# Kernel optimization log

Hardware: AMD Instinct MI355X
Metric: run time of the kernel (lower is better)

## Reference

```python
import jax
import jax.numpy as jnp
from jax import lax
import numpy as np

D_MODEL = 1024
BATCH = 16
SEQ = 256
DEPTH = 1
DEC_BATCH = 4
DEC_SEQ = 2048

GRID_W = 64
CHUNK = 64
RET_HEADS = 4
RET_DK = 128
RET_DV = 256
DN_HEADS = 4
DN_DK = 128
DN_DV = 256
CONV_WIDTH = 3
ROPE_BASE = 10000.0
EPS = 1e-6
D_FF = (((8 * D_MODEL + 2) // 3) + 255) // 256 * 256
RET_QK = RET_HEADS * RET_DK
RET_VW = RET_HEADS * RET_DV
DN_QK = DN_HEADS * DN_DK
DN_VW = DN_HEADS * DN_DV
DN_CONV_CH = 2 * DN_QK + DN_VW
IN_WIDTHS = (RET_QK, RET_QK, RET_VW, RET_VW, DN_QK, DN_QK, DN_VW, DN_VW, 2 * DN_HEADS, 2 * DN_HEADS, D_MODEL, D_MODEL)
IN_COLS = 2 * RET_QK + 2 * RET_VW + 2 * DN_QK + 2 * DN_VW + 4 * DN_HEADS + 2 * D_MODEL


def _split_cols(t, widths):
    idx, acc = [], 0
    for w in widths[:-1]:
        acc += w
        idx.append(acc)
    return jnp.split(t, idx, axis=-1)


def _rmsnorm(x, w):
    xf = x.astype(jnp.float32)
    y = xf * lax.rsqrt(jnp.mean(xf * xf, axis=-1, keepdims=True) + EPS)
    return (y * w.astype(jnp.float32)).astype(x.dtype)


def _l2norm(x):
    xf = x.astype(jnp.float32)
    return xf * lax.rsqrt(jnp.sum(xf * xf, axis=-1, keepdims=True) + EPS)


def _flip(t):
    return t[:, ::-1]


def _to_chunks(t):
    B, L = t.shape[:2]
    t = t.reshape((B, L // CHUNK, CHUNK) + t.shape[2:])
    perm = (1, 0, 3, 2) + tuple(range(4, t.ndim))
    return jnp.transpose(t, perm)


def _from_chunks(t):
    n, B, H, C, d = t.shape
    return jnp.transpose(t, (1, 0, 3, 2, 4)).reshape(B, n * C, H, d)


def _grid_rope(L):
    rows = L // GRID_W
    row_idx = jnp.repeat(jnp.arange(rows, dtype=jnp.float32), GRID_W)
    col_idx = (jnp.arange(L) % GRID_W).astype(jnp.float32)
    n_freq = RET_DK // 4
    freqs = ROPE_BASE ** (-jnp.arange(n_freq, dtype=jnp.float32) / n_freq)
    ang = jnp.concatenate([row_idx[:, None] * freqs, col_idx[:, None] * freqs], axis=-1)
    return jnp.cos(ang), jnp.sin(ang)


def _apply_rope(x, cos, sin):
    xp = x.astype(jnp.float32).reshape(x.shape[:-1] + (x.shape[-1] // 2, 2))
    x0, x1 = xp[..., 0], xp[..., 1]
    c, s = cos[None, :, None, :], sin[None, :, None, :]
    out = jnp.stack([x0 * c - x1 * s, x0 * s + x1 * c], axis=-1)
    return out.reshape(x.shape).astype(x.dtype)


def _short_conv(x, w):
    C = x.shape[-1]
    pad = CONV_WIDTH // 2
    return lax.conv_general_dilated(x, w[:, None, :].astype(x.dtype), window_strides=(1,), padding=[(pad, pad)], dimension_numbers=('NWC', 'WIO', 'NWC'), feature_group_count=C)


def _retention_chunked(q, k, v, log_gamma, s0):
    qc, kc, vc = (_to_chunks(t.astype(jnp.float32)) for t in (q, k, v))
    pos = jnp.arange(CHUNK, dtype=jnp.float32)
    diff = pos[:, None] - pos[None, :]
    lower = diff >= 0
    lg = log_gamma.astype(jnp.float32)[:, None, None]
    intra = jnp.where(lower, jnp.exp(lg * jnp.where(lower, diff, 0.0)), 0.0)
    q_dec = jnp.exp(lg[:, :, 0] * (pos + 1.0))
    k_dec = jnp.exp(lg[:, :, 0] * (CHUNK - 1.0 - pos))
    c_dec = jnp.exp(lg[:, 0, 0] * CHUNK)

    def step(S, inp):
        qi, ki, vi = inp
        scores = jnp.einsum('bhid,bhjd->bhij', qi, ki) * intra
        o = jnp.einsum('bhij,bhjv->bhiv', scores, vi) + jnp.einsum('bhid,bhdv->bhiv', qi, S) * q_dec[..., None]
        S = S * c_dec[:, None, None] + jnp.einsum('bhjd,bhjv->bhdv', ki * k_dec[..., None], vi)
        return S, o

    S, oc = lax.scan(step, s0.astype(jnp.float32), (qc, kc, vc))
    return _from_chunks(oc), S


def _gated_delta_chunked(q, k, v, beta, log_alpha, s0):
    qc, kc, vc = (_to_chunks(t.astype(jnp.float32)) for t in (q, k, v))
    bc, ac = _to_chunks(beta.astype(jnp.float32)), _to_chunks(log_alpha.astype(jnp.float32))
    tril = jnp.tril(jnp.ones((CHUNK, CHUNK), dtype=bool))
    strict = jnp.tril(jnp.ones((CHUNK, CHUNK), dtype=bool), -1)
    eye = jnp.eye(CHUNK, dtype=jnp.float32)

    def step(S, inp):
        qi, ki, vi, bi, ai = inp
        g = jnp.cumsum(ai, axis=-1)
        decay = jnp.exp(jnp.where(tril, g[..., :, None] - g[..., None, :], -jnp.inf))
        kb = ki * bi[..., None]
        a_mat = eye + jnp.where(strict, jnp.einsum('bhid,bhjd->bhij', kb, ki) * decay, 0.0)
        u = lax.linalg.triangular_solve(a_mat, vi * bi[..., None], left_side=True, lower=True, unit_diagonal=True)
        w = lax.linalg.triangular_solve(a_mat, kb * jnp.exp(g)[..., None], left_side=True, lower=True, unit_diagonal=True)
        v_new = u - jnp.einsum('bhcd,bhdv->bhcv', w, S)
        scores = jnp.einsum('bhid,bhjd->bhij', qi, ki) * decay
        o = jnp.einsum('bhcd,bhdv->bhcv', qi * jnp.exp(g)[..., None], S) + jnp.einsum('bhij,bhjv->bhiv', scores, v_new)
        g_last = g[..., -1:]
        S = S * jnp.exp(g_last)[..., None] + jnp.einsum('bhcd,bhcv->bhdv', ki * jnp.exp(g_last - g)[..., None], v_new)
        return S, o

    S, oc = lax.scan(step, s0.astype(jnp.float32), (qc, kc, vc, bc, ac))
    return _from_chunks(oc), S


def _token_mixers(h, p, s_ret0, s_dn0, rope):
    B, L, _ = h.shape
    proj = h @ p['w_in']
    r_q, r_k, r_v, r_g, d_q, d_k, d_v, d_z, d_b, d_a, g_r, g_d = _split_cols(proj, IN_WIDTHS)

    rq = r_q.reshape(B, L, RET_HEADS, RET_DK) * (RET_DK ** -0.5)
    rk = r_k.reshape(B, L, RET_HEADS, RET_DK)
    rv = r_v.reshape(B, L, RET_HEADS, RET_DV)
    if rope is not None:
        rq = _apply_rope(rq, rope[0], rope[1])
        rk = _apply_rope(rk, rope[0], rope[1])
    log_gamma = jax.nn.log_sigmoid(p['ret_decay_logit'].astype(jnp.float32))
    o_f, sr_f = _retention_chunked(rq, rk, rv, log_gamma[0], s_ret0[:, 0])
    o_b, sr_b = _retention_chunked(_flip(rq), _flip(rk), _flip(rv), log_gamma[1], s_ret0[:, 1])
    o_r = o_f + _flip(o_b)
    mu = jnp.mean(o_r, axis=-1, keepdims=True)
    var = jnp.mean(jnp.square(o_r - mu), axis=-1, keepdims=True)
    o_r = (o_r - mu) * lax.rsqrt(var + EPS) * p['ret_gn_w'].astype(jnp.float32).reshape(RET_HEADS, RET_DV)
    y_r = (jax.nn.silu(r_g) * o_r.reshape(B, L, RET_VW).astype(h.dtype)) @ p['w_ret_o']

    qkv = jax.nn.silu(_short_conv(jnp.concatenate([d_q, d_k, d_v], axis=-1), p['conv_w']))
    dq, dk, dv = _split_cols(qkv, (DN_QK, DN_QK, DN_VW))
    dq = _l2norm(dq.reshape(B, L, DN_HEADS, DN_DK)) * (DN_DK ** -0.5)
    dk = _l2norm(dk.reshape(B, L, DN_HEADS, DN_DK))
    dv = dv.reshape(B, L, DN_HEADS, DN_DV)
    beta = jax.nn.sigmoid(d_b.astype(jnp.float32)).reshape(B, L, 2, DN_HEADS)
    log_alpha = -jnp.exp(p['dn_a_log'].astype(jnp.float32)) * jax.nn.softplus(d_a.astype(jnp.float32).reshape(B, L, 2, DN_HEADS) + p['dn_dt_bias'].astype(jnp.float32))
    od_f, sd_f = _gated_delta_chunked(dq, dk, dv, beta[:, :, 0], log_alpha[:, :, 0], s_dn0[:, 0])
    od_b, sd_b = _gated_delta_chunked(_flip(dq), _flip(dk), _flip(dv), _flip(beta[:, :, 1]), _flip(log_alpha[:, :, 1]), s_dn0[:, 1])
    o_d = od_f + _flip(od_b)
    o_d = o_d * lax.rsqrt(jnp.mean(o_d * o_d, axis=-1, keepdims=True) + EPS) * p['dn_norm_w'].astype(jnp.float32)
    o_d = o_d * jax.nn.silu(d_z.astype(jnp.float32).reshape(B, L, DN_HEADS, DN_DV))
    y_d = o_d.reshape(B, L, DN_VW).astype(h.dtype) @ p['w_dn_o']

    merged = jax.nn.sigmoid(g_r) * y_r + jax.nn.sigmoid(g_d) * y_d
    out = merged @ p['w_out']
    return out, jnp.stack([sr_f, sr_b], axis=1), jnp.stack([sd_f, sd_b], axis=1)


def _layer(x, cond, s_ret0, s_dn0, rope, p):
    mod = (jax.nn.silu(cond) @ p['w_mod'] + p['b_mod'])[:, None, :]
    sh1, sc1, g1, sh2, sc2, g2 = jnp.split(mod, 6, axis=-1)
    nw = p['norm_w']
    h = _rmsnorm(x, nw[0]) * (1 + sc1) + sh1
    m, s_ret, s_dn = _token_mixers(h, p, s_ret0, s_dn0, rope)
    x = x + g1 * _rmsnorm(m, nw[1])
    h = _rmsnorm(x, nw[2]) * (1 + sc2) + sh2
    gate, up = jnp.split(h @ p['w_ffn_in'], 2, axis=-1)
    f = (jax.nn.silu(gate) * up) @ p['w_ffn_out']
    x = x + g2 * _rmsnorm(f, nw[3])
    return x, s_ret, s_dn


def setup_inputs(seed: int = 0) -> dict:
    key = jax.random.key(seed)
    ks = jax.random.split(key, 24)
    f32 = jnp.float32

    def nrm(k, shape, scale):
        return jax.random.normal(k, shape, f32) * scale

    heads_exp = 5.0 + jnp.arange(RET_HEADS, dtype=f32)
    ret_logit0 = jnp.log(jnp.exp2(heads_exp) - 1.0)
    dt = jnp.exp(jax.random.uniform(ks[12], (DEPTH, 2, DN_HEADS), f32, np.log(1e-3), np.log(1e-1)))
    return {
        'x_prompt': nrm(ks[0], (BATCH, SEQ, D_MODEL), 1.0),
        'x_sample': nrm(ks[1], (DEC_BATCH, DEC_SEQ, D_MODEL), 1.0),
        'c': nrm(ks[2], (DEC_BATCH, D_MODEL), 1.0),
        'state_ret': nrm(ks[3], (DEC_BATCH, DEPTH, 2, RET_HEADS, RET_DK, RET_DV), 0.1),
        'state_dn': nrm(ks[4], (DEC_BATCH, DEPTH, 2, DN_HEADS, DN_DK, DN_DV), 0.1),
        'c_ctx': nrm(ks[5], (D_MODEL,), 1.0),
        'w_mod': nrm(ks[6], (DEPTH, D_MODEL, 6 * D_MODEL), 0.5 * D_MODEL ** -0.5),
        'b_mod': nrm(ks[7], (DEPTH, 6 * D_MODEL), 0.02),
        'norm_w': 1.0 + nrm(ks[8], (DEPTH, 4, D_MODEL), 0.02),
        'w_in': nrm(ks[9], (DEPTH, D_MODEL, IN_COLS), D_MODEL ** -0.5),
        'conv_w': nrm(ks[10], (DEPTH, CONV_WIDTH, DN_CONV_CH), CONV_WIDTH ** -0.5),
        'ret_decay_logit': ret_logit0 + nrm(ks[11], (DEPTH, 2, RET_HEADS), 0.1),
        'ret_gn_w': 1.0 + nrm(ks[13], (DEPTH, RET_VW), 0.02),
        'dn_a_log': jnp.log(jax.random.uniform(ks[14], (DEPTH, 2, DN_HEADS), f32, 1.0, 16.0)),
        'dn_dt_bias': dt + jnp.log(-jnp.expm1(-dt)),
        'dn_norm_w': 1.0 + nrm(ks[15], (DEPTH, DN_DV), 0.02),
        'w_ret_o': nrm(ks[16], (DEPTH, RET_VW, D_MODEL), RET_VW ** -0.5),
        'w_dn_o': nrm(ks[17], (DEPTH, DN_VW, D_MODEL), DN_VW ** -0.5),
        'w_out': nrm(ks[18], (DEPTH, D_MODEL, D_MODEL), D_MODEL ** -0.5),
        'w_ffn_in': nrm(ks[19], (DEPTH, D_MODEL, 2 * D_FF), D_MODEL ** -0.5),
        'w_ffn_out': nrm(ks[20], (DEPTH, D_FF, D_MODEL), D_FF ** -0.5),
    }


def reference(x_prompt, x_sample, c, state_ret, state_dn, c_ctx, w_mod, b_mod, norm_w, w_in, conv_w, ret_decay_logit, ret_gn_w, dn_a_log, dn_dt_bias, dn_norm_w, w_ret_o, w_dn_o, w_out, w_ffn_in, w_ffn_out):
    rope = _grid_rope(x_sample.shape[1])
    ctx_cond = c_ctx[None, :]
    n_ctx = x_prompt.shape[0]
    zero_ret = jnp.zeros((n_ctx, 2, RET_HEADS, RET_DK, RET_DV), jnp.float32)
# ... rest of the reference not shown
```

## Files before the change

### kernel.hip

```cpp
#include <hip/hip_runtime.h>
#include <hip/hip_cooperative_groups.h>
#include <cstdio>
#include <cstdint>
namespace cg = cooperative_groups;

#define LAS __attribute__((address_space(3)))
typedef unsigned short bf16_t;
typedef short bf16x8 __attribute__((ext_vector_type(8)));
typedef float f32x4 __attribute__((ext_vector_type(4)));
typedef float f32x2 __attribute__((ext_vector_type(2)));
typedef unsigned u32x4 __attribute__((ext_vector_type(4)));
typedef unsigned u32x2 __attribute__((ext_vector_type(2)));

constexpr int D = 1024, MCTX = 4096, MLAT = 8192, MTOT = 12288, LCTX = 256, LLAT = 2048, NCTX = 16, NLAT = 4;
constexpr int NH = 4, DK = 128, DV = 256, DFF = 2816, INC = 8208;
constexpr float EPS = 1e-6f;
constexpr float QSCALE = 0.08838834764831845f;
constexpr int NTHREADS = 512, NWAVES = 8;
constexpr int LDS_BYTES = 135168;
constexpr int Q_RQ = 0, Q_RK = 512, Q_RV = 1024, Q_DQ = 2048, Q_DK = 2560, Q_DV = 3072, LDQ = 4096;
constexpr int G_RG = 0, G_DZ = 1024, G_GR = 2048, G_GD = 3072, LDG = 4096;
constexpr int C_RQ = 0, C_RG = 2048, C_DQ = 3072, C_DZ = 5120, C_DB = 6144, C_GR = 6160;

constexpr size_t MiB = 1u << 20;
constexpr size_t WS_MOD = 0;
constexpr size_t WS_ROPE = 128 * 1024;
constexpr size_t WS_BAR = 1152 * 1024;
constexpr size_t WS_BA = 1280 * 1024;
constexpr size_t WS_WQKV = 2 * MiB;
constexpr size_t WS_WGATE = 10 * MiB;
constexpr size_t WS_WRO = 18 * MiB, WS_WDO = 20 * MiB, WS_WOUT = 22 * MiB;
constexpr size_t WS_H = 24 * MiB;
constexpr size_t WS_QKV = 48 * MiB;
constexpr size_t WS_MATS_DN = 144 * MiB;
constexpr size_t WS_MATS_RT = 170 * MiB;
constexpr size_t WS_KB = 182 * MiB;
constexpr size_t WS_HALO = 194 * MiB;
constexpr size_t WS_O = 196 * MiB;
constexpr size_t WS_END = 244 * MiB;
constexpr size_t WS_AR = 144 * MiB, WS_AD = 168 * MiB, WS_MERGED = 144 * MiB;
constexpr size_t WS_WF1 = 144 * MiB, WS_WF2 = 155 * MiB;

struct Params {
  const float* in[21];
  float* out;
  unsigned char* ws;
};
enum { I_XP = 0, I_XS, I_C, I_SRET, I_SDN, I_CCTX, I_WMOD, I_BMOD, I_NORMW, I_WIN, I_CONVW, I_DECAY, I_GNW, I_ALOG, I_DTB, I_DNW, I_WRO, I_WDO, I_WOUT, I_WF1, I_WF2 };

__device__ __forceinline__ float bf2f(unsigned short b) { return __uint_as_float((unsigned)b << 16); }
__device__ __forceinline__ unsigned f2bf(float f) { unsigned u = __float_as_uint(f); return (u + 0x7fffu + ((u >> 16) & 1u)) >> 16; }
__device__ __forceinline__ unsigned pk2(float lo, float hi) { return f2bf(lo) | (f2bf(hi) << 16); }
__device__ __forceinline__ unsigned cvt_pk_bf16(float lo, float hi) { unsigned r; asm volatile("v_cvt_pk_bf16_f32 %0, %1, %2" : "=v"(r) : "v"(lo), "v"(hi)); return r; }
__device__ __forceinline__ float lo_bf(unsigned w) { return __uint_as_float(w << 16); }
__device__ __forceinline__ float hi_bf(unsigned w) { return __uint_as_float(w & 0xffff0000u); }
__device__ __forceinline__ float siluf(float x) { return x / (1.f + __expf(-x)); }
__device__ __forceinline__ float sigmf(float x) { return 1.f / (1.f + __expf(-x)); }
__device__ __forceinline__ float softplusf(float x) { return x > 20.f ? x : log1pf(expf(x)); }
__device__ __forceinline__ float wave_sum(float v) {
#pragma unroll
  for (int o = 1; o < 64; o <<= 1) v += __shfl_xor(v, o);
  return v;
}
__device__ __forceinline__ int lane_id() { return (int)__builtin_amdgcn_mbcnt_hi(~0u, __builtin_amdgcn_mbcnt_lo(~0u, 0u)); }
__device__ __forceinline__ int cond_of_row(int m) { return m < MCTX ? 0 : 1 + (m - MCTX) / LLAT; }
__device__ __forceinline__ const float* xrow(const Params& p, int m) { return m < MCTX ? p.in[I_XP] + (size_t)m * D : p.in[I_XS] + (size_t)(m - MCTX) * D; }


__device__ __forceinline__ int lane_id();
#define XB_TMO      128
#define XB_XCNT(j)  (256  + 64 * (j))
#define XB_XSUB(j)  (1280 + 64 * (j))
#define XB_XGEN(j)  (2304 + 64 * (j))
#define XB_TOP      3328
#define XB_TOPGEN   3392
#define XCD_BAR_WORDS 3456
#define XB_SPIN_CAP (1u << 18)
__device__ __forceinline__ unsigned xb_ld(unsigned* p)              { return __hip_atomic_load(p, __ATOMIC_RELAXED, __HIP_MEMORY_SCOPE_AGENT); }
__device__ __forceinline__ unsigned xb_add(unsigned* p, unsigned v) { return __hip_atomic_fetch_add(p, v, __ATOMIC_RELAXED, __HIP_MEMORY_SCOPE_AGENT); }
__device__ __forceinline__ unsigned xb_xcc_id() { return (unsigned)__builtin_amdgcn_s_getreg((3 << 11) | 20) & 0xFu; }
#define XB_SPIN(cond, bar) do { unsigned _sp = 0; while (cond) { __builtin_amdgcn_s_sleep(1); \
    if ((++_sp & 255u) == 0u) { if (xb_ld(&(bar)[XB_TMO])) break; if (_sp > XB_SPIN_CAP) { atomicAdd(&(bar)[XB_TMO], 1u); break; } } } } while (0)
struct XcdBarrier { unsigned* bar; unsigned x; volatile LAS unsigned* st; };
__device__ __forceinline__ XcdBarrier xcd_barrier_post(unsigned* bar, volatile LAS unsigned* st) {
  XcdBarrier b; b.bar = bar; b.x = xb_xcc_id(); b.st = st;
  if (threadIdx.x == 0) (void)xb_add(&bar[XB_XCNT(b.x)], 1u);
  return b;
}
__device__ __forceinline__ void xcd_barrier_complete(unsigned* bar, unsigned x, unsigned& nloc, unsigned& nx) {
  const unsigned G = gridDim.x * gridDim.y * gridDim.z;
  unsigned sum, cnt, mine, sp = 0u;
  for (;;) {
    sum = 0u; cnt = 0u; mine = 0u;
#pragma unroll
    for (unsigned j = 0; j < 16; ++j) { const unsigned c = xb_ld(&bar[XB_XCNT(j)]); sum += c; cnt += (c > 0u) ? 1u : 0u; mine = (j == x) ? c : mine; }
    if (sum == G) break;
    __builtin_amdgcn_s_sleep(1);
    if ((++sp & 255u) == 0u) { if (xb_ld(&bar[XB_TMO])) break; if (sp > XB_SPIN_CAP) { atomicAdd(&bar[XB_TMO], 1u); break; } }
  }
  nloc = mine > 0u ? mine : 1u; nx = cnt > 0u ? cnt : 1u;
}
__device__ __forceinline__ void xcd_barrier(const XcdBarrier& b, const int wave) {
  asm volatile("s_waitcnt vmcnt(0)" ::: "memory");
  __syncthreads();
  if (wave == 0 && lane_id() == 0) {
    unsigned* bar = b.bar;
    __builtin_amdgcn_s_waitcnt(0);
    unsigned nloc = b.st[0], nx = b.st[1];
    if (nloc == 0u) { xcd_barrier_complete(bar, b.x, nloc, nx); b.st[0] = nloc; b.st[1] = nx; }
    const unsigned old = xb_add(&bar[XB_XSUB(b.x)], 1u);
    const unsigned gen = old / nloc;
    if (old + 1u == (gen + 1u) * nloc) {
      __builtin_amdgcn_fence(__ATOMIC_RELEASE, "agent");
      asm volatile("s_waitcnt vmcnt(0)" ::: "memory");
      const unsigned og = xb_add(&bar[XB_TOP], 1u);
      const unsigned tg = og / nx;
      if (og + 1u == (tg + 1u) * nx) xb_add(&bar[XB_TOPGEN], 1u);
      else XB_SPIN(xb_ld(&bar[XB_TOPGEN]) == tg, bar);
      __builtin_amdgcn_fence(__ATOMIC_ACQUIRE, "agent");
      xb_add(&bar[XB_XGEN(b.x)], 1u);
      asm volatile("s_waitcnt vmcnt(0)" ::: "memory");
    } else {
      XB_SPIN(xb_ld(&bar[XB_XGEN(b.x)]) == gen, bar);
      __builtin_amdgcn_fence(__ATOMIC_ACQUIRE, "agent");
      asm volatile("s_waitcnt vmcnt(0)" ::: "memory");
    }
  }
  __syncthreads();
}

namespace pg8 {
constexpr int BM = 256, BK = 64, HALF = 128, HTB = HALF * BK * 2, STAGE_BYTES = 8 * HTB, NXCD = 8, WGM = 8;
__host__ __device__ __forceinline__ int lds_byte(int r, int c) { const int st = (r >> 4) * 2 + (c >> 5), rr = r & 15, cc = c & 31, ob = rr * 64 + cc * 2; return st * 1024 + (ob ^ (((ob >> 9) & 1) << 5)); }
__host__ __device__ __forceinline__ void stage_rc(int b, int& R, int& C) { const int st = b / 1024, sb = b % 1024, swz = sb ^ (((sb >> 9) & 1) << 5); R = (st >> 1) * 16 + swz / 64; C = (st & 1) * 32 + (swz % 64) / 2; }
__host__ __device__ __forceinline__ int perm32(int rho) { const int n = rho >> 4, i = rho & 15; return 8 * (i >> 2) + 4 * n + (i & 3); }
struct Unit { int pm, pn; };
struct Gemm { const bf16_t* A; const bf16_t* Bt; int M, N, K; };
struct StaticOrder {
  int nM, nN, nwg, G, c;
  __host__ __device__ void init(int M, int N, int G_, int c_) { nM = M / BM; nN = N / BM; nwg = nM * nN; G = G_; c = c_; }
// ... 342 lines not shown
      LAS float* scond = (LAS float*)lds;
      LAS float* red = scond + 5 * D;
      for (int i = tid; i < 5 * D; i += NTHREADS) { const int c = i >> 10, k = i & 1023; scond[i] = siluf(c == 0 ? p.in[I_CCTX][k] : p.in[I_C][(c - 1) * D + k]); }
      __syncthreads();
      for (int it = bid; it < 6 * D / 32; it += G) {
        const int col = it * 32 + (lane & 31), rpar = lane >> 5;
        float acc[5] = {0.f, 0.f, 0.f, 0.f, 0.f};
        const float* wm = p.in[I_WMOD] + (size_t)(128 * wave + rpar) * 6 * D + col;
#pragma unroll 16
        for (int i = 0; i < 64; ++i) { const float wv = wm[(size_t)(2 * i) * 6 * D]; const int k = 128 * wave + 2 * i + rpar;
#pragma unroll
          for (int c = 0; c < 5; ++c) acc[c] += scond[c * D + k] * wv; }
#pragma unroll
        for (int c = 0; c < 5; ++c) { acc[c] += __shfl_xor(acc[c], 32); if (lane < 32) red[(wave * 5 + c) * 32 + lane] = acc[c]; }
        __syncthreads();
        if (tid < 160) { const int c = tid >> 5, n = tid & 31; float s = 0.f;
#pragma unroll
          for (int ww = 0; ww < 8; ++ww) s += red[(ww * 5 + c) * 32 + n];
          MOD[c * 6 * D + it * 32 + n] = s + p.in[I_BMOD][it * 32 + n]; }
        __syncthreads();
      }
    }
    for (int i = bid * NTHREADS + tid; i < LLAT * 64; i += G * NTHREADS) { const int l = i >> 6, pr = i & 63;
      const float freq = powf(10000.f, -(float)(pr & 31) / 32.f); const float ang = (pr < 32 ? (float)(l >> 6) : (float)(l & 63)) * freq;
      ROPE[i] = (f32x2){cosf(ang), sinf(ang)}; }
    if (bid == 0 && tid < 8) DECLG[tid] = -softplusf(-p.in[I_DECAY][tid]);
  }
  GRID_BARRIER();

  {
    PHASE_TID();
    LAS float* wba = (LAS float*)lds;
    for (int i = tid; i < D * 16; i += NTHREADS) wba[(i & 15) * 1028 + (i >> 4)] = p.in[I_WIN][(size_t)(i >> 4) * INC + C_DB + (i & 15)];
    __syncthreads();
    const float* nw = p.in[I_NORMW];
    for (int m = gw; m < MTOT; m += ngw) {
      const float* xr = xrow(p, m); const float* md = MOD + (size_t)cond_of_row(m) * 6 * D;
      f32x4 x4[4], w4[4], sc4[4], sh4[4]; float s = 0.f;
#pragma unroll
      for (int j = 0; j < 4; ++j) { const int c0 = 4 * lane + 256 * j; x4[j] = *(const f32x4*)(xr + c0); w4[j] = *(const f32x4*)(nw + c0); sc4[j] = *(const f32x4*)(md + D + c0); sh4[j] = *(const f32x4*)(md + c0); }
#pragma unroll
      for (int j = 0; j < 4; ++j) s += (x4[j].x * x4[j].x + x4[j].y * x4[j].y) + (x4[j].z * x4[j].z + x4[j].w * x4[j].w);
      const float r = rsqrtf(wave_sum(s) * (1.f / D) + EPS);
      float dots[16];
#pragma unroll
      for (int n = 0; n < 16; ++n) dots[n] = 0.f;
#pragma unroll
      for (int j = 0; j < 4; ++j) { const int c0 = 4 * lane + 256 * j;
        const f32x4 h = x4[j] * r * w4[j] * (sc4[j] + 1.f) + sh4[j];
        u32x2 o; o.x = pk2(h.x, h.y); o.y = pk2(h.z, h.w);
        *(u32x2*)(HB + (size_t)m * D + c0) = o;
#pragma unroll
        for (int n = 0; n < 16; ++n) { const f32x4 wv = *(const LAS f32x4*)(wba + n * 1028 + c0); dots[n] += (h.x * wv.x + h.y * wv.y) + (h.z * wv.z + h.w * wv.w); }
        __builtin_amdgcn_sched_barrier(0);
      }
#pragma unroll
      for (int n = 0; n < 16; ++n) dots[n] = wave_sum(dots[n]);
      if (lane < 8) {
        float db = dots[0], da = dots[8];
#pragma unroll
        for (int n = 1; n < 8; ++n) { db = lane == n ? dots[n] : db; da = lane == n ? dots[8 + n] : da; }
        BA[(size_t)m * 16 + lane] = sigmf(db);
        BA[(size_t)m * 16 + 8 + lane] = -expf(p.in[I_ALOG][lane]) * softplusf(da + p.in[I_DTB][lane]);
      }
    }
  }
  GRID_BARRIER();

  {
    pg8::Gemm g{HB, WQKV, MTOT, 4096, D}; pg8::StaticOrder S; S.init(MTOT, 4096, G, bid);
    pg8::EpiQKV E{QKV, LDQ, HALO};
    pg8::gemm_phase<pg8::EpiQKV, pg8::StaticOrder, true, true>(lds, g, S, E, wave);
  }
  GRID_BARRIER();

  {
    PHASE_TID();
    constexpr int PI_RQ = 0, PI_RK = 16384, PI_DQ = 32768, PI_DK = 49152;
    constexpr int PM_QKR = 65536, PM_QKD = PM_QKR + 17408, PM_KKD = PM_QKD + 17408;
    constexpr int PV = PM_KKD + 17408;
    constexpr int PL_F = 0, PL_B = 17408, PT_F = 34816, PT_B = 52224;
    const int w = wave;
    const float* cw = p.in[I_CONVW];
    for (int item = bid; item < 768; item += G) {
      int lane_o = lane_id(); asm volatile("" : "+v"(lane_o));
      const int lane = lane_o, tid = (wave << 6) | lane, r32 = lane & 31, hl = lane >> 5;
      const int gc = item >> 2, h = item & 3, row0 = gc * 64; const bool lat = row0 >= MCTX;
      const int L = lat ? LLAT : LCTX, t0 = lat ? ((row0 - MCTX) & (LLAT - 1)) : (row0 & (LCTX - 1));
      const float lgf = DECLG[h], lgb = DECLG[4 + h];
      __syncthreads();
      const int s1row = tid >> 3; const size_t s1m = (size_t)row0 + s1row;
      u32x4 qraw[2], kraw[2];
#pragma unroll
      for (int c = 0; c < 2; ++c) { const int ch = (tid & 7) * 2 + c;
        qraw[c] = *(const u32x4*)(QKV + s1m * LDQ + Q_RQ + h * DK + ch * 8); kraw[c] = *(const u32x4*)(QKV + s1m * LDQ + Q_RK + h * DK + ch * 8); }
      const int ach = tid & 15;
      u32x4 rawa[2][2][3];
#pragma unroll
      for (int ps = 0; ps < 2; ++ps)
#pragma unroll
        for (int wh = 0; wh < 2; ++wh)
#pragma unroll
          for (int wd = 0; wd < 3; ++wd) { const int row = (tid >> 4) + 32 * ps, rr = row + wd - 1, t = t0 + rr; const int dch = wh * 512 + h * DK + ach * 8;
            u32x4 x = (u32x4){0u, 0u, 0u, 0u};
            if (t >= 0 && t < L) {
              if (rr < 0) x = *(const u32x4*)(HALO + ((size_t)(gc - 1) * 2 + 1) * 2048 + dch);
              else if (rr > 63) x = *(const u32x4*)(HALO + ((size_t)(gc + 1) * 2 + 0) * 2048 + dch);
              else x = *(const u32x4*)(QKV + (size_t)(row0 + rr) * LDQ + Q_DQ + dch); }
            rawa[ps][wh][wd] = x; }
      u32x4 rawb[4][3];
#pragma unroll
      for (int n = 0; n < 4; ++n)
#pragma unroll
        for (int wd = 0; wd < 3; ++wd) { const int idx = tid + 512 * n, row = idx >> 5, ch = idx & 31, rr = row + wd - 1, t = t0 + rr; const int dch = 1024 + h * DV + ch * 8;
          u32x4 x = (u32x4){0u, 0u, 0u, 0u};
          if (t >= 0 && t < L) {
            if (rr < 0) x = *(const u32x4*)(HALO + ((size_t)(gc - 1) * 2 + 1) * 2048 + dch);
            else if (rr > 63) x = *(const u32x4*)(HALO + ((size_t)(gc + 1) * 2 + 0) * 2048 + dch);
            else x = *(const u32x4*)(QKV + (size_t)(row0 + rr) * LDQ + Q_DQ + dch); }
          rawb[n][wd] = x; }
      float ba4[4] = {0.f, 0.f, 0.f, 0.f};
      if (tid < 64) { const float* ba = BA + (size_t)(row0 + tid) * 16; ba4[0] = ba[h]; ba4[1] = ba[4 + h]; ba4[2] = ba[8 + h]; ba4[3] = ba[12 + h]; }
      asm volatile("s_waitcnt vmcnt(0)" ::: "memory");
      __syncthreads();
      {
        const int row = s1row; const size_t m = s1m;
        const float kfs = __expf(lgf * (float)(63 - row)), kbs = __expf(lgb * (float)row);
#pragma unroll
        for (int c = 0; c < 2; ++c) { const int ch = (tid & 7) * 2 + c;
          bf16_t* qp = QKV + m * LDQ + Q_RQ + h * DK + ch * 8; bf16_t* kp = QKV + m * LDQ + Q_RK + h * DK + ch * 8;
          const u32x4 qw = qraw[c], kw = kraw[c];
          float q[8] = {lo_bf(qw.x), hi_bf(qw.x), lo_bf(qw.y), hi_bf(qw.y), lo_bf(qw.z), hi_bf(qw.z), lo_bf(qw.w), hi_bf(qw.w)};
          float k[8] = {lo_bf(kw.x), hi_bf(kw.x), lo_bf(kw.y), hi_bf(kw.y), lo_bf(kw.z), hi_bf(kw.z), lo_bf(kw.w), hi_bf(kw.w)};
#pragma unroll
          for (int e = 0; e < 8; ++e) q[e] *= QSCALE;
          if (lat) {
#pragma unroll
            for (int e = 0; e < 4; ++e) { const f32x2 cs = ROPE[(t0 + row) * 64 + ch * 4 + e];
              const float a = q[2 * e] * cs.x - q[2 * e + 1] * cs.y, b = q[2 * e] * cs.y + q[2 * e + 1] * cs.x; q[2 * e] = a; q[2 * e + 1] = b;
              const float c2 = k[2 * e] * cs.x - k[2 * e + 1] * cs.y, d2 = k[2 * e] * cs.y + k[2 * e + 1] * cs.x; k[2 * e] = c2; k[2 * e + 1] = d2; }
          }
          u32x4 o; o.x = pk2(q[0], q[1]); o.y = pk2(q[2], q[3]); o.z = pk2(q[4], q[5]); o.w = pk2(q[6], q[7]);
          *(u32x4*)qp = o; *(LAS u32x4*)(lds + PI_RQ + off_b(row, ch)) = o;
          o.x = pk2(k[0], k[1]); o.y = pk2(k[2], k[3]); o.z = pk2(k[4], k[5]); o.w = pk2(k[6], k[7]);
          *(LAS u32x4*)(lds + PI_RK + off_b(row, ch)) = o;
          o.x = pk2(k[0] * kfs, k[1] * kfs); o.y = pk2(k[2] * kfs, k[3] * kfs); o.z = pk2(k[4] * kfs, k[5] * kfs); o.w = pk2(k[6] * kfs, k[7] * kfs);
          *(u32x4*)kp = o;
          o.x = pk2(k[0] * kbs, k[1] * kbs); o.y = pk2(k[2] * kbs, k[3] * kbs); o.z = pk2(k[4] * kbs, k[5] * kbs); o.w = pk2(k[6] * kbs, k[7] * kbs);
          *(u32x4*)(KBUF + m * 512 + h * DK + ch * 8) = o;
        }
      }
      {
        const int ch = ach;
#pragma unroll
        for (int ps = 0; ps < 2; ++ps)
#pragma unroll
          for (int wh = 0; wh < 2; ++wh) { const int row = (tid >> 4) + 32 * ps; const int dch = wh * 512 + h * DK + ch * 8;
            float a[8] = {0.f, 0.f, 0.f, 0.f, 0.f, 0.f, 0.f, 0.f};
#pragma unroll
            for (int wd = 0; wd < 3; ++wd) { const u32x4 x = rawa[ps][wh][wd]; const f32x4 w0 = *(const f32x4*)(cw + wd * 2048 + dch), w1 = *(const f32x4*)(cw + wd * 2048 + dch + 4);
              a[0] += lo_bf(x.x) * w0.x; a[1] += hi_bf(x.x) * w0.y; a[2] += lo_bf(x.y) * w0.z; a[3] += hi_bf(x.y) * w0.w;
              a[4] += lo_bf(x.z) * w1.x; a[5] += hi_bf(x.z) * w1.y; a[6] += lo_bf(x.w) * w1.z; a[7] += hi_bf(x.w) * w1.w; }
            float ss = 0.f;
#pragma unroll
            for (int e = 0; e < 8; ++e) { a[e] = siluf(a[e]); ss += a[e] * a[e]; }
            ss += __shfl_xor(ss, 1); ss += __shfl_xor(ss, 2); ss += __shfl_xor(ss, 4); ss += __shfl_xor(ss, 8);
            const float sc = rsqrtf(ss + EPS) * (wh == 0 ? QSCALE : 1.f);
            u32x4 o; o.x = pk2(a[0] * sc, a[1] * sc); o.y = pk2(a[2] * sc, a[3] * sc); o.z = pk2(a[4] * sc, a[5] * sc); o.w = pk2(a[6] * sc, a[7] * sc);
            *(u32x4*)(QKV + (size_t)(row0 + row) * LDQ + Q_DQ + dch) = o;
            *(LAS u32x4*)(lds + (wh ? PI_DK : PI_DQ) + off_b(row, ch)) = o; }
      }
      {
#pragma unroll
        for (int n = 0; n < 4; ++n) { const int idx = tid + 512 * n, row = idx >> 5, ch = idx & 31; const int dch = 1024 + h * DV + ch * 8;
          float a[8] = {0.f, 0.f, 0.f, 0.f, 0.f, 0.f, 0.f, 0.f};
#pragma unroll
          for (int wd = 0; wd < 3; ++wd) { const u32x4 x = rawb[n][wd]; const f32x4 w0 = *(const f32x4*)(cw + wd * 2048 + dch), w1 = *(const f32x4*)(cw + wd * 2048 + dch + 4);
            a[0] += lo_bf(x.x) * w0.x; a[1] += hi_bf(x.x) * w0.y; a[2] += lo_bf(x.y) * w0.z; a[3] += hi_bf(x.y) * w0.w;
            a[4] += lo_bf(x.z) * w1.x; a[5] += hi_bf(x.z) * w1.y; a[6] += lo_bf(x.w) * w1.z; a[7] += hi_bf(x.w) * w1.w; }
          u32x4 o; o.x = pk2(siluf(a[0]), siluf(a[1])); o.y = pk2(siluf(a[2]), siluf(a[3])); o.z = pk2(siluf(a[4]), siluf(a[5])); o.w = pk2(siluf(a[6]), siluf(a[7]));
          *(u32x4*)(QKV + (size_t)(row0 + row) * LDQ + Q_DQ + dch) = o; }
      }
      __syncthreads();
      {
        const int mi = (w >> 1) & 1, nj = w & 1;
        if (w < 4) {
          f32x16 a1 = zero16(), a2 = zero16();
#pragma unroll 2
          for (int ks = 0; ks < 8; ++ks) { a1 = MFMA32(lds_rd128(lds + PI_RQ, rowfrag_off(lane, mi, ks)), lds_rd128(lds + PI_RK, rowfrag_off(lane, nj, ks)), a1);
            a2 = MFMA32(lds_rd128(lds + PI_DQ, rowfrag_off(lane, mi, ks)), lds_rd128(lds + PI_DK, rowfrag_off(lane, nj, ks)), a2); }
          LAS float* m1 = (LAS float*)(lds + PM_QKR); LAS float* m2 = (LAS float*)(lds + PM_QKD);
#pragma unroll
          for (int reg = 0; reg < 16; ++reg) { const int o = (32 * mi + crow(reg, hl)) * 68 + 32 * nj + r32; m1[o] = a1[reg]; m2[o] = a2[reg]; }
        } else {
          f32x16 a1 = zero16();
#pragma unroll 2
          for (int ks = 0; ks < 8; ++ks) a1 = MFMA32(lds_rd128(lds + PI_DK, rowfrag_off(lane, mi, ks)), lds_rd128(lds + PI_DK, rowfrag_off(lane, nj, ks)), a1);
          LAS float* m1 = (LAS float*)(lds + PM_KKD);
#pragma unroll
          for (int reg = 0; reg < 16; ++reg) m1[(32 * mi + crow(reg, hl)) * 68 + 32 * nj + r32] = a1[reg];
        }
      }
      LAS float* vecs = (LAS float*)(lds + PV);
      if (tid < 64) {
        const float bf = ba4[0], bb = ba4[1], af = ba4[2], ab = ba4[3];
        float xf = af, xb = ab;
#pragma unroll
        for (int o = 1; o < 64; o <<= 1) { const float yf = __shfl_up(xf, o), yb = __shfl_up(xb, o); if (lane >= o) { xf += yf; xb += yb; } }
        const float totf = __shfl(xf, 63), totb = __shfl(xb, 63);
        vecs[tid] = bf; vecs[64 + tid] = bb; vecs[128 + tid] = xf; vecs[192 + tid] = totb - xb + ab;
        if (tid == 0) { vecs[256] = totf; vecs[257] = totb; }
      }
      __syncthreads();
      unsigned char* blob_rt = MATS_RT + (size_t)((gc * 4 + h) * 2) * RT_BLOB; unsigned char* blob_dn = MATS_DN + (size_t)((gc * 4 + h) * 2) * DN_BLOB;
      const int lp = tid & 63, fi = tid >> 6, fmt = fi >> 2, fks = fi & 3, frow = 32 * fmt + (lp & 31), fhq = lp >> 5;
      {
        const LAS float* m1 = (const LAS float*)(lds + PM_QKR); const LAS float* m2 = (const LAS float*)(lds + PM_QKD);
        const float gfi = vecs[128 + frow], gbi = vecs[192 + frow];
        f32x8 pf, pb, df, db;
#pragma unroll
        for (int jj = 0; jj < 8; ++jj) { const int j = 16 * fks + 8 * (jj >> 2) + 4 * fhq + (jj & 3);
          const float x = m1[frow * 68 + j], y = m2[frow * 68 + j];
          pf[jj] = j <= frow ? x * __expf(lgf * (float)(frow - j)) : 0.f; pb[jj] = j >= frow ? x * __expf(lgb * (float)(j - frow)) : 0.f;
          df[jj] = j <= frow ? y * __expf(gfi - vecs[128 + j]) : 0.f; db[jj] = j >= frow ? y * __expf(gbi - vecs[192 + j]) : 0.f; }
        *(bf16x8*)(blob_rt + (fi * 64 + lp) * 16) = cvt8(pf); *(bf16x8*)(blob_rt + RT_BLOB + (fi * 64 + lp) * 16) = cvt8(pb);
        *(bf16x8*)(blob_dn + 8192 + (fi * 64 + lp) * 16) = cvt8(df); *(bf16x8*)(blob_dn + DN_BLOB + 8192 + (fi * 64 + lp) * 16) = cvt8(db);
        const LAS float* m3 = (const LAS float*)(lds + PM_KKD);
        float* lf = (float*)(LSCR + (size_t)((gc * 4 + h) * 2) * LSCR_STRIDE); float* lb = (float*)(LSCR + (size_t)((gc * 4 + h) * 2 + 1) * LSCR_STRIDE);
#pragma unroll
        for (int n = 0; n < 8; ++n) { const int e = tid + 512 * n, i = e >> 6, j = e & 63; const float kk = m3[i * 68 + j];
          lf[e] = j < i ? vecs[i] * kk * __expf(vecs[128 + i] - vecs[128 + j]) : 0.f;
          lb[e] = j > i ? vecs[64 + i] * kk * __expf(vecs[192 + i] - vecs[192 + j]) : 0.f; }
        if (tid < 64) { lf[4096 + tid] = vecs[tid]; lb[4096 + tid] = vecs[64 + tid]; }
        if (tid < 64) { const float gf = vecs[128 + tid], gb = vecs[192 + tid], glf = vecs[256], glb = vecs[257];
          float* vf = (float*)(blob_dn + 16384); float* vb = (float*)(blob_dn + DN_BLOB + 16384);
          vf[tid] = __expf(gf); vf[64 + tid] = __expf(glf - gf); vb[tid] = __expf(gb); vb[64 + tid] = __expf(glb - gb);
          if (tid == 0) { vf[128] = __expf(glf); vb[128] = __expf(glb); } }
      }
    }
  }
  GRID_BARRIER();

  {
    PHASE_TID();
    LAS unsigned short* tl = (LAS unsigned short*)(lds + wave * 16384);
    for (int it = gw; it < 1536; it += ngw) {
      int lane_o = lane_id(); asm volatile("" : "+v"(lane_o));
      const int ln = lane_o; const bool flip = it & 1; const int cl = flip ? 63 - ln : ln;
      const float* Lm = (const float*)(LSCR + (size_t)it * LSCR_STRIDE);
      float T[64], Lr[64];
#pragma unroll
      for (int i = 0; i < 64; ++i) Lr[i] = Lm[(flip ? 63 - i : i) * 64 + cl];
      const float bc = Lm[4096 + cl];
      __builtin_amdgcn_sched_barrier(0);
#pragma unroll
      for (int i = 0; i < 64; ++i) {
        const float lrow = Lr[i];
        float t0 = (ln == i) ? 1.f : 0.f, t1 = 0.f;
#pragma unroll
        for (int j = 0; j < i; ++j) { const float lj = __int_as_float(__builtin_amdgcn_readlane(__float_as_int(lrow), j)); if (j & 1) t1 -= lj * T[j]; else t0 -= lj * T[j]; }
        T[i] = t0 + t1;
        __builtin_amdgcn_sched_barrier(0);
      }
#pragma unroll
      for (int i = 0; i < 64; ++i) tl[(flip ? 63 - i : i) * 72 + cl] = (unsigned short)f2bf(T[i] * bc);
      asm volatile("s_waitcnt lgkmcnt(0)" ::: "memory");
      unsigned char* blob = MATS_DN + (size_t)it * DN_BLOB;
      const int frow = ln & 31, fhq = ln >> 5;
#pragma unroll
      for (int f = 0; f < 8; ++f) { const int mt = f >> 2, ks = f & 3;
        const LAS unsigned short* rp = tl + (32 * mt + frow) * 72 + 16 * ks + 4 * fhq;
        const u32x2 lo = *(const LAS u32x2*)rp, hi = *(const LAS u32x2*)(rp + 8);
        *(u32x4*)(blob + (f * 64 + ln) * 16) = (u32x4){lo.x, lo.y, hi.x, hi.y}; }
      asm volatile("s_waitcnt lgkmcnt(0)" ::: "memory");
    }
  }
  GRID_BARRIER();

  {
    PHASE_TID();
    const int w = wave, cb = (w & 3) * 32; const bool act = w < 4;
    LAS float* qdec = (LAS float*)(lds + SC_VEC);
    const int stride = bid < 128 ? 1000000 : (G - 128);
    for (int item = bid; item < 640; item += stride) {
      const int ci = item >> 1, half = item & 1;
      int lane_c = lane_id(); asm volatile("" : "+v"(lane_c));
      const int lane = lane_c, tid = (wave << 6) | lane, r32 = lane & 31, hl = lane >> 5;
      int type, sq, h, dir, chunk0, nsteps; bool lat;
// ... 293 lines not shown
```

Measured before the change: 946.5 us.

## Prefetch next work item's conv/QK loads in phase 2 and use fast reciprocal

The per-item global loads for the retention Q/K, the conv window rows and the beta/alpha values in the chunk-prep phase now go through a macro. The first item's loads are issued before the loop, and each iteration issues the next item's loads after its conv writes, so they overlap the MFMA and scan work. The leading __syncthreads of the loop is removed. SiLU and sigmoid use the hardware reciprocal instead of a division, and pk2 uses the compiler's packed bf16 conversion. This holds many more registers live across the loop body, which may raise register pressure or cause spills.

After: 935.6 us. Within noise of the previous version (-1.2%).

```diff
diff --git a/kernel.hip b/kernel.hip
--- a/kernel.hip
+++ b/kernel.hip
@@ -50,12 +50,13 @@
 
 __device__ __forceinline__ float bf2f(unsigned short b) { return __uint_as_float((unsigned)b << 16); }
 __device__ __forceinline__ unsigned f2bf(float f) { unsigned u = __float_as_uint(f); return (u + 0x7fffu + ((u >> 16) & 1u)) >> 16; }
-__device__ __forceinline__ unsigned pk2(float lo, float hi) { return f2bf(lo) | (f2bf(hi) << 16); }
+typedef __bf16 bfx2_t __attribute__((ext_vector_type(2)));
+__device__ __forceinline__ unsigned pk2(float lo, float hi) { const f32x2 t = {lo, hi}; return __builtin_bit_cast(unsigned, __builtin_convertvector(t, bfx2_t)); }
 __device__ __forceinline__ unsigned cvt_pk_bf16(float lo, float hi) { unsigned r; asm volatile("v_cvt_pk_bf16_f32 %0, %1, %2" : "=v"(r) : "v"(lo), "v"(hi)); return r; }
 __device__ __forceinline__ float lo_bf(unsigned w) { return __uint_as_float(w << 16); }
 __device__ __forceinline__ float hi_bf(unsigned w) { return __uint_as_float(w & 0xffff0000u); }
-__device__ __forceinline__ float siluf(float x) { return x / (1.f + __expf(-x)); }
-__device__ __forceinline__ float sigmf(float x) { return 1.f / (1.f + __expf(-x)); }
+__device__ __forceinline__ float siluf(float x) { return x * __builtin_amdgcn_rcpf(1.f + __expf(-x)); }
+__device__ __forceinline__ float sigmf(float x) { return __builtin_amdgcn_rcpf(1.f + __expf(-x)); }
 __device__ __forceinline__ float softplusf(float x) { return x > 20.f ? x : log1pf(expf(x)); }
 __device__ __forceinline__ float wave_sum(float v) {
 #pragma unroll
@@ -564,47 +565,41 @@
     constexpr int PL_F = 0, PL_B = 17408, PT_F = 34816, PT_B = 52224;
     const int w = wave;
     const float* cw = p.in[I_CONVW];
+    u32x4 qraw[2], kraw[2], rawa[2][2][3], rawb[4][3]; float ba4[4] = {0.f, 0.f, 0.f, 0.f};
+#define P2_LOADS(ITEM, TID) do { const int gc_ = (ITEM) >> 2, h_ = (ITEM) & 3, row0_ = gc_ * 64; const bool lat_ = row0_ >= MCTX; \
+      const int L_ = lat_ ? LLAT : LCTX, t0_ = lat_ ? ((row0_ - MCTX) & (LLAT - 1)) : (row0_ & (LCTX - 1)); \
+      const size_t s1m_ = (size_t)row0_ + ((TID) >> 3); \
+      _Pragma("unroll") for (int c = 0; c < 2; ++c) { const int ch = ((TID) & 7) * 2 + c; \
+        qraw[c] = *(const u32x4*)(QKV + s1m_ * LDQ + Q_RQ + h_ * DK + ch * 8); kraw[c] = *(const u32x4*)(QKV + s1m_ * LDQ + Q_RK + h_ * DK + ch * 8); } \
+      _Pragma("unroll") for (int ps = 0; ps < 2; ++ps) _Pragma("unroll") for (int wh = 0; wh < 2; ++wh) _Pragma("unroll") for (int wd = 0; wd < 3; ++wd) { \
+          const int row = ((TID) >> 4) + 32 * ps, rr = row + wd - 1, t = t0_ + rr; const int dch = wh * 512 + h_ * DK + ((TID) & 15) * 8; \
+          u32x4 x = (u32x4){0u, 0u, 0u, 0u}; \
+          if (t >= 0 && t < L_) { \
+            if (rr < 0) x = *(const u32x4*)(HALO + ((size_t)(gc_ - 1) * 2 + 1) * 2048 + dch); \
+            else if (rr > 63) x = *(const u32x4*)(HALO + ((size_t)(gc_ + 1) * 2 + 0) * 2048 + dch); \
+            else x = *(const u32x4*)(QKV + (size_t)(row0_ + rr) * LDQ + Q_DQ + dch); } \
+          rawa[ps][wh][wd] = x; } \
+      _Pragma("unroll") for (int n = 0; n < 4; ++n) _Pragma("unroll") for (int wd = 0; wd < 3; ++wd) { \
+          const int idx = (TID) + 512 * n, row = idx >> 5, ch = idx & 31, rr = row + wd - 1, t = t0_ + rr; const int dch = 1024 + h_ * DV + ch * 8; \
+          u32x4 x = (u32x4){0u, 0u, 0u, 0u}; \
+          if (t >= 0 && t < L_) { \
+            if (rr < 0) x = *(const u32x4*)(HALO + ((size_t)(gc_ - 1) * 2 + 1) * 2048 + dch); \
+            else if (rr > 63) x = *(const u32x4*)(HALO + ((size_t)(gc_ + 1) * 2 + 0) * 2048 + dch); \
+            else x = *(const u32x4*)(QKV + (size_t)(row0_ + rr) * LDQ + Q_DQ + dch); } \
+          rawb[n][wd] = x; } \
+      if ((TID) < 64) { const float* ba = BA + (size_t)(row0_ + (TID)) * 16; ba4[0] = ba[h_]; ba4[1] = ba[4 + h_]; ba4[2] = ba[8 + h_]; ba4[3] = ba[12 + h_]; } } while (0)
+    if (bid < 768) { int lane_q = lane_id(); asm volatile("" : "+v"(lane_q)); const int tid_q = (wave << 6) | lane_q; P2_LOADS(bid, tid_q); }
     for (int item = bid; item < 768; item += G) {
       int lane_o = lane_id(); asm volatile("" : "+v"(lane_o));
       const int lane = lane_o, tid = (wave << 6) | lane, r32 = lane & 31, hl = lane >> 5;
       const int gc = item >> 2, h = item & 3, row0 = gc * 64; const bool lat = row0 >= MCTX;
-      const int L = lat ? LLAT : LCTX, t0 = lat ? ((row0 - MCTX) & (LLAT - 1)) : (row0 & (LCTX - 1));
+      const int t0 = lat ? ((row0 - MCTX) & (LLAT - 1)) : (row0 & (LCTX - 1));
       const float lgf = DECLG[h], lgb = DECLG[4 + h];
-      __syncthreads();
       const int s1row = tid >> 3; const size_t s1m = (size_t)row0 + s1row;
-      u32x4 qraw[2], kraw[2];
-#pragma unroll
-      for (int c = 0; c < 2; ++c) { const int ch = (tid & 7) * 2 + c;
-        qraw[c] = *(const u32x4*)(QKV + s1m * LDQ + Q_RQ + h * DK + ch * 8); kraw[c] = *(const u32x4*)(QKV + s1m * LDQ + Q_RK + h * DK + ch * 8); }
       const int ach = tid & 15;
-      u32x4 rawa[2][2][3];
-#pragma unroll
-      for (int ps = 0; ps < 2; ++ps)
-#pragma unroll
-        for (int wh = 0; wh < 2; ++wh)
-#pragma unroll
-          for (int wd = 0; wd < 3; ++wd) { const int row = (tid >> 4) + 32 * ps, rr = row + wd - 1, t = t0 + rr; const int dch = wh * 512 + h * DK + ach * 8;
-            u32x4 x = (u32x4){0u, 0u, 0u, 0u};
-            if (t >= 0 && t < L) {
-              if (rr < 0) x = *(const u32x4*)(HALO + ((size_t)(gc - 1) * 2 + 1) * 2048 + dch);
-              else if (rr > 63) x = *(const u32x4*)(HALO + ((size_t)(gc + 1) * 2 + 0) * 2048 + dch);
-              else x = *(const u32x4*)(QKV + (size_t)(row0 + rr) * LDQ + Q_DQ + dch); }
-            rawa[ps][wh][wd] = x; }
-      u32x4 rawb[4][3];
-#pragma unroll
-      for (int n = 0; n < 4; ++n)
-#pragma unroll
-        for (int wd = 0; wd < 3; ++wd) { const int idx = tid + 512 * n, row = idx >> 5, ch = idx & 31, rr = row + wd - 1, t = t0 + rr; const int dch = 1024 + h * DV + ch * 8;
-          u32x4 x = (u32x4){0u, 0u, 0u, 0u};
-          if (t >= 0 && t < L) {
-            if (rr < 0) x = *(const u32x4*)(HALO + ((size_t)(gc - 1) * 2 + 1) * 2048 + dch);
-            else if (rr > 63) x = *(const u32x4*)(HALO + ((size_t)(gc + 1) * 2 + 0) * 2048 + dch);
-            else x = *(const u32x4*)(QKV + (size_t)(row0 + rr) * LDQ + Q_DQ + dch); }
-          rawb[n][wd] = x; }
-      float ba4[4] = {0.f, 0.f, 0.f, 0.f};
-      if (tid < 64) { const float* ba = BA + (size_t)(row0 + tid) * 16; ba4[0] = ba[h]; ba4[1] = ba[4 + h]; ba4[2] = ba[8 + h]; ba4[3] = ba[12 + h]; }
       asm volatile("s_waitcnt vmcnt(0)" ::: "memory");
       __syncthreads();
+      const float ba_bf = ba4[0], ba_bb = ba4[1], ba_af = ba4[2], ba_ab = ba4[3];
       {
         const int row = s1row; const size_t m = s1m;
         const float kfs = __expf(lgf * (float)(63 - row)), kbs = __expf(lgb * (float)row);
@@ -663,6 +658,7 @@
           u32x4 o; o.x = pk2(siluf(a[0]), siluf(a[1])); o.y = pk2(siluf(a[2]), siluf(a[3])); o.z = pk2(siluf(a[4]), siluf(a[5])); o.w = pk2(siluf(a[6]), siluf(a[7]));
           *(u32x4*)(QKV + (size_t)(row0 + row) * LDQ + Q_DQ + dch) = o; }
       }
+      if (item + G < 768) P2_LOADS(item + G, tid);
       __syncthreads();
       {
         const int mi = (w >> 1) & 1, nj = w & 1;
@@ -685,7 +681,7 @@
       }
       LAS float* vecs = (LAS float*)(lds + PV);
       if (tid < 64) {
-        const float bf = ba4[0], bb = ba4[1], af = ba4[2], ab = ba4[3];
+        const float bf = ba_bf, bb = ba_bb, af = ba_af, ab = ba_ab;
         float xf = af, xb = ab;
 #pragma unroll
         for (int o = 1; o < 64; o <<= 1) { const float yf = __shfl_up(xf, o), yb = __shfl_up(xb, o); if (lane >= o) { xf += yf; xb += yb; } }
```
